# Optimization experiments

Measured on AMD Instinct MI355X. Metric: run time of the kernel, lower is better.

## Reference

```python
"""Hybrid YOCO-style decoder trunk: stick-breaking attention layer(s) followed by
dilated sliding-window attention layer(s) that all read one shared K/V.

Inputs:  x (BATCH, SEQ, D_MODEL) float32 plus learned parameters.
Output:  (BATCH, SEQ, D_MODEL) float32.
"""
import math
import jax, jax.numpy as jnp
from jax import lax

D_MODEL = 1024
BATCH = 16
SEQ = 2048
DEPTH = 2

N_HEADS = 16
HEAD_DIM = D_MODEL // N_HEADS
N_A_LAYERS = DEPTH // 2
N_B_LAYERS = DEPTH - N_A_LAYERS
Q_BLOCK = 128
DILATED_GROUPS = ((128, 1), (512, 4), (2048, 16))
N_GROUPS = len(DILATED_GROUPS)
NUM_BUCKETS = 32
MAX_DISTANCE = 2048
D_FF = -(-8 * D_MODEL // (3 * 256)) * 256
RMS_EPS = 1e-6
NEG_INF = -1e30


def rms_norm(x, g):
    xf = x.astype(jnp.float32)
    y = xf * lax.rsqrt(jnp.mean(xf * xf, axis=-1, keepdims=True) + RMS_EPS)
    return (y * g.astype(jnp.float32)).astype(x.dtype)


def swiglu(x, w_gate_up, w_down):
    gate, up = jnp.split(x @ w_gate_up, 2, axis=-1)
    return (jax.nn.silu(gate) * up) @ w_down


def stick_breaking_attention(q, k, v):
    """q,k,v: (B,H,S,dh). A[t,s] = beta_ts * prod_{s<j<t}(1-beta_tj), s<t, beta = sigmoid(q.k/sqrt(dh))."""
    b, h, s, dh = q.shape
    nb = s // Q_BLOCK
    scale = dh ** -0.5
    kf = k.astype(jnp.float32)
    vf = v.astype(jnp.float32)
    qb = q.reshape(b, h, nb, Q_BLOCK, dh).transpose(2, 0, 1, 3, 4)
    key_pos = jnp.arange(s)

    def one_block(args):
        q_blk, j = args
        z = jnp.einsum('bhqd,bhkd->bhqk', q_blk.astype(jnp.float32), kf) * scale
        q_pos = j * Q_BLOCK + jnp.arange(Q_BLOCK)
        strict = key_pos[None, :] < q_pos[:, None]
        log_stay = jnp.where(strict, jax.nn.log_sigmoid(-z), 0.0)
        after = jnp.concatenate([log_stay[..., 1:], jnp.zeros_like(log_stay[..., :1])], axis=-1)
        log_a = jax.nn.log_sigmoid(z) + lax.cumsum(after, axis=3, reverse=True)
        a = jnp.where(strict, jnp.exp(log_a), 0.0)
        return jnp.einsum('bhqk,bhkd->bhqd', a, vf)

    out = lax.map(one_block, (qb, jnp.arange(nb)))
    return out.transpose(1, 2, 0, 3, 4).reshape(b, h, s, dh).astype(q.dtype)


def mixer_a(xn, w_qkv, w_o):
    b, s, _ = xn.shape
    qkv = (xn @ w_qkv).reshape(b, s, 3, N_HEADS, HEAD_DIM)
    q = qkv[:, :, 0].transpose(0, 2, 1, 3)
    k = qkv[:, :, 1].transpose(0, 2, 1, 3)
    v = qkv[:, :, 2].transpose(0, 2, 1, 3)
    o = stick_breaking_attention(q, k, v)
    return o.transpose(0, 2, 1, 3).reshape(b, s, D_MODEL) @ w_o


def to_strided_blocks(t, dilation):
    """(B,S,H,dh) -> (B,d,H,nb,BLK,dh): residue class r holds positions r, r+d, r+2d, ..."""
    b, s, h, dh = t.shape
    L = s // dilation
    nb = -(-L // Q_BLOCK)
    t = t.reshape(b, L, dilation, h, dh).transpose(0, 2, 3, 1, 4)
    t = jnp.pad(t, ((0, 0), (0, 0), (0, 0), (0, nb * Q_BLOCK - L), (0, 0)))
    return t.reshape(b, dilation, h, nb, Q_BLOCK, dh)


def banded_keys(kb):
    """(B,d,H,nb,BLK,dh) -> (B,d,H,nb,2*BLK,dh): previous block followed by current block."""
    prev = jnp.concatenate([jnp.zeros_like(kb[:, :, :, :1]), kb[:, :, :, :-1]], axis=3)
    return jnp.concatenate([prev, kb], axis=4)


def from_strided_blocks(t, s):
    """(B,d,H,nb,BLK,...) -> (B,S,H,...)."""
    b, d, h, nb, blk = t.shape[:5]
    rest = t.shape[5:]
    L = s // d
    t = t.reshape((b, d, h, nb * blk) + rest)[:, :, :, :L]
    t = jnp.moveaxis(t, 3, 1)
    return t.reshape((b, s, h) + rest)


def relative_bucket(distance):
    """T5 unidirectional bucketing of non-negative token distance into NUM_BUCKETS."""
    max_exact = NUM_BUCKETS // 2
    n = jnp.maximum(distance, 0)
    large = max_exact + (jnp.log(jnp.maximum(n, 1).astype(jnp.float32) / max_exact)
                         / math.log(MAX_DISTANCE / max_exact)
                         * (NUM_BUCKETS - max_exact)).astype(jnp.int32)
    large = jnp.minimum(large, NUM_BUCKETS - 1)
    return jnp.where(n < max_exact, n, large)


def dilated_group_attention(qb, kk, vv, rel_bias, window, dilation):
    """qb: (B,d,H,nb,BLK,dh); kk,vv: (B,d,H,nb,2BLK,dh). Returns output and log-denominator."""
    nb = qb.shape[3]
    w_sub = window // dilation
    scale = HEAD_DIM ** -0.5
    i = jnp.arange(Q_BLOCK)[:, None]
    m = jnp.arange(2 * Q_BLOCK)[None, :]
    rel = Q_BLOCK + i - m
    band = (rel >= 0) & (rel <= w_sub)
    blk = jnp.arange(nb)[:, None, None]
    valid = band[None] & (blk * Q_BLOCK - Q_BLOCK + m[None] >= 0)
    bias = rel_bias[relative_bucket(rel * dilation)]
    bias = jnp.transpose(bias, (2, 0, 1))[:, None].astype(jnp.float32)
    s = jnp.einsum('brhnqd,brhnkd->brhnqk', qb.astype(jnp.float32), kk.astype(jnp.float32)) * scale + bias
    s = jnp.where(valid, s, NEG_INF)
    lse = jax.nn.logsumexp(s, axis=-1)
    p = jnp.exp(s - lse[..., None])
    o = jnp.einsum('brhnqk,brhnkd->brhnqd', p, vv.astype(jnp.float32))
    return o, lse


def shared_kv_from(x, g_kv, w_kv):
    """One K/V for every B layer: per dilation group, strided-gathered banded keys/values."""
    b, s, _ = x.shape
    kv = (rms_norm(x, g_kv) @ w_kv).reshape(b, s, N_GROUPS, 2, N_HEADS, HEAD_DIM)
    out = []
    for g, (_, dilation) in enumerate(DILATED_GROUPS):
        out.append(banded_keys(to_strided_blocks(kv[:, :, g, 0], dilation)))
        out.append(banded_keys(to_strided_blocks(kv[:, :, g, 1], dilation)))
    return out


def mixer_b(xn, shared_kv, w_q, w_o, rel_bias):
    b, s, _ = xn.shape
    q = (xn @ w_q).reshape(b, s, N_GROUPS, N_HEADS, HEAD_DIM)
    outs, lses = [], []
    for g, (window, dilation) in enumerate(DILATED_GROUPS):
        qb = to_strided_blocks(q[:, :, g], dilation)
        o, lse = dilated_group_attention(qb, shared_kv[2 * g], shared_kv[2 * g + 1], rel_bias, window, dilation)
        outs.append(from_strided_blocks(o, s))
        lses.append(from_strided_blocks(lse, s))
    o = jnp.stack(outs, axis=0)
    lse = jnp.stack(lses, axis=0)
    wts = jax.nn.softmax(lse, axis=0)
    o = jnp.sum(wts[..., None] * o, axis=0)
    return o.reshape(b, s, D_MODEL).astype(xn.dtype) @ w_o


def setup_inputs(seed: int = 0) -> dict:
    key = jax.random.key(seed)
    ks = jax.random.split(key, 12)
    f32 = jnp.float32
    d = D_MODEL
    x = jax.random.normal(ks[0], (BATCH, SEQ, d), f32)
    norm_gains = 1.0 + 0.1 * jax.random.normal(ks[1], (DEPTH, 4, d), f32)
    w_qkv_a = jax.random.normal(ks[2], (N_A_LAYERS, d, 3 * d), f32) * d ** -0.5
    w_o_a = jax.random.normal(ks[3], (N_A_LAYERS, d, d), f32) * d ** -0.5
    g_kv = 1.0 + 0.1 * jax.random.normal(ks[4], (d,), f32)
    w_kv_b = jax.random.normal(ks[5], (d, N_GROUPS * 2 * d), f32) * d ** -0.5
    w_q_b = jax.random.normal(ks[6], (N_B_LAYERS, d, N_GROUPS * d), f32) * d ** -0.5
    w_o_b = jax.random.normal(ks[7], (N_B_LAYERS, d, d), f32) * d ** -0.5
    rel_bias = 0.5 * jax.random.normal(ks[8], (NUM_BUCKETS, N_HEADS), f32)
    w_gate_up = jax.random.normal(ks[9], (DEPTH, d, 2 * D_FF), f32) * d ** -0.5
    w_down = jax.random.normal(ks[10], (DEPTH, D_FF, d), f32) * D_FF ** -0.5
    return {"x": x, "norm_gains": norm_gains, "w_qkv_a": w_qkv_a, "w_o_a": w_o_a,
            "g_kv": g_kv, "w_kv_b": w_kv_b, "w_q_b": w_q_b, "w_o_b": w_o_b,
            "rel_bias": rel_bias, "w_gate_up": w_gate_up, "w_down": w_down}


def reference(x, norm_gains, w_qkv_a, w_o_a, g_kv, w_kv_b, w_q_b, w_o_b, rel_bias, w_gate_up, w_down):
    shared_kv = None
    for layer in range(DEPTH):
        g = norm_gains[layer]
        h = rms_norm(x, g[0])
        if layer < N_A_LAYERS:
            h = mixer_a(h, w_qkv_a[layer], w_o_a[layer])
        else:
            if layer == N_A_LAYERS:
                shared_kv = shared_kv_from(x, g_kv, w_kv_b)
            j = layer - N_A_LAYERS
            h = mixer_b(h, shared_kv, w_q_b[j], w_o_b[j], rel_bias)
        x = x + rms_norm(h, g[1])
        h = swiglu(rms_norm(x, g[2]), w_gate_up[layer], w_down[layer])
        x = x + rms_norm(h, g[3])
    return x
```

## Files before the change

### kernel.hip

```cpp
#include <hip/hip_runtime.h>
#include <hip/hip_cooperative_groups.h>
#include <cstdio>
#include <cstdint>
namespace cg = cooperative_groups;
namespace pg8 {
#define PG8_LAS __attribute__((address_space(3)))
typedef unsigned short bf16_t;
typedef short bf16x8 __attribute__((ext_vector_type(8)));
typedef float f32x4 __attribute__((ext_vector_type(4)));
typedef unsigned u32x4 __attribute__((ext_vector_type(4)));
constexpr int BM = 256, BK = 64, HALF = 128, HTB = HALF * BK * 2  , STAGE_BYTES = 8 * HTB, NXCD = 8, WGM = 8;

__host__ __device__ __forceinline__ int lds_byte(int r, int c) { const int st = (r >> 4) * 2 + (c >> 5), rr = r & 15, cc = c & 31, ob = rr * 64 + cc * 2; return st * 1024 + (ob ^ (((ob >> 9) & 1) << 5)); }
__host__ __device__ __forceinline__ void stage_rc(int b, int& R, int& C) { const int st = b / 1024, sb = b % 1024, swz = sb ^ (((sb >> 9) & 1) << 5); R = (st >> 1) * 16 + swz / 64; C = (st & 1) * 32 + (swz % 64) / 2; }
__host__ __device__ __forceinline__ int perm32(int rho) { const int n = rho >> 4, i = rho & 15; return 8 * (i >> 2) + 4 * n + (i & 3); }

struct Unit { int pm, pn; };
struct Gemm { const bf16_t* A; const bf16_t* Bt; int M, N, K; };

struct StaticOrder {
    int nM, nN, nwg, G, c;
    __host__ __device__ void init(int M, int N, int G_, int c_) { nM = M / BM; nN = N / BM; nwg = nM * nN; G = G_; c = c_; }
    __host__ __device__ bool next(int i, Unit& u) const {
        const long L = (long)i * G + c; if (L >= nwg) return false;
        int wgid = (int)L; { const int q = nwg / NXCD, r = nwg % NXCD, xcd = wgid % NXCD, off = wgid / NXCD; wgid = (xcd < r ? xcd * (q + 1) : r * (q + 1) + (xcd - r) * q) + off; }
        const int nig = WGM * nN, gid = wgid / nig, fm = gid * WGM, gsz = (nM - fm) < WGM ? (nM - fm) : WGM;
        u.pm = fm + ((wgid % nig) % gsz); u.pn = (wgid % nig) / gsz; return true;
    }
    __device__ __forceinline__ void a_ready(const Unit&) const {}
    __device__ __forceinline__ void done(const Unit&) const {}
};


typedef float f32x2_t __attribute__((ext_vector_type(2))); typedef __bf16 bf16x2_t __attribute__((ext_vector_type(2)));
__device__ __forceinline__ unsigned cvtpk(float lo, float hi) { f32x2_t v = {lo, hi}; bf16x2_t b = __builtin_convertvector(v, bf16x2_t); return __builtin_bit_cast(unsigned, b); }

struct EpiStore {
    static constexpr bool PERM = true, AFTER_DRAIN = false;
    bf16_t* O; int ldc;
    __device__ __forceinline__ void operator()(const f32x4 (&acc)[2][2][4][2], const Unit& u, int wr, int wc, int fr, int fq) const {
        const int row0 = u.pm * BM + wr * 64 + fr; const int col0 = u.pn * BM + wc * 32 + 8 * fq;
#pragma unroll
        for (int ai = 0; ai < 2; ++ai)
#pragma unroll
            for (int m = 0; m < 4; ++m) { bf16_t* rowp = O + (size_t)(row0 + ai * HALF + m * 16) * ldc + col0;
#pragma unroll
                for (int bj = 0; bj < 2; ++bj) { const f32x4 v0 = acc[ai][bj][m][0], v1 = acc[ai][bj][m][1];
                    u32x4 w; w.x = cvtpk(v0[0], v0[1]); w.y = cvtpk(v0[2], v0[3]); w.z = cvtpk(v1[0], v1[1]); w.w = cvtpk(v1[2], v1[3]);
                    *(u32x4*)(rowp + bj * HALF) = w; } }
    }
};
struct EpiSwiglu {
    static constexpr bool PERM = true, AFTER_DRAIN = false;
    bf16_t* O; int ldc;
    __device__ __forceinline__ float act(float g, float u) const { const float e = __builtin_amdgcn_exp2f(-1.4426950408889634f * g); return g * u * __builtin_amdgcn_rcpf(1.0f + e); }
    __device__ __forceinline__ void operator()(const f32x4 (&acc)[2][2][4][2], const Unit& u, int wr, int wc, int fr, int fq) const {
        const int row0 = u.pm * BM + wr * 64 + fr; const int col0 = u.pn * HALF + wc * 32 + 8 * fq;
#pragma unroll
        for (int ai = 0; ai < 2; ++ai)
#pragma unroll
            for (int m = 0; m < 4; ++m) { bf16_t* rowp = O + (size_t)(row0 + ai * HALF + m * 16) * ldc + col0;
                const f32x4 g0 = acc[ai][0][m][0], g1 = acc[ai][0][m][1], u0 = acc[ai][1][m][0], u1 = acc[ai][1][m][1];
                u32x4 w; w.x = cvtpk(act(g0[0], u0[0]), act(g0[1], u0[1])); w.y = cvtpk(act(g0[2], u0[2]), act(g0[3], u0[3]));
                w.z = cvtpk(act(g1[0], u1[0]), act(g1[1], u1[1])); w.w = cvtpk(act(g1[2], u1[2]), act(g1[3], u1[3]));
                *(u32x4*)rowp = w; }
    }
};

template <class Epi, class Sched, bool ALIGN_EPI = false, bool SP2 = false>
__device__ __forceinline__ void gemm_phase(PG8_LAS unsigned char* lds, const Gemm g, const Sched& S, const Epi& E) {
    const int tid = threadIdx.x, wid = __builtin_amdgcn_readfirstlane(tid >> 6), lane = tid & 63, wr = wid >> 2, wc = wid & 3, fr = lane & 15, fq = lane >> 4;
    const int K = g.K, nt = K / BK;
    unsigned voffA, voffB;
    { int R, C; stage_rc(tid * 16, R, C); const int Rb = Epi::PERM ? ((R & ~31) + perm32(R & 31)) : R;
        voffA = (unsigned)(R * K + C) * 2u; voffB = (unsigned)(Rb * K + C) * 2u; }
    const size_t rstep = (size_t)64 * K * 2;
    const size_t kstep = (size_t)(BK * 2);
    const size_t hstep = (size_t)HALF * K * 2;
    const size_t tstep = 2 * hstep;
    const unsigned ldsw = (unsigned)wid * 1024u;
    const int aoff = lds_byte(wr * 64 + fr, fq * 8), boff = lds_byte(wc * 32 + fr, fq * 8);
#define PG8_SA(b, h) (((b) * 2 + (h)) * HTB)
#define PG8_SB(b, h) ((4 + (b) * 2 + (h)) * HTB)
#define PG8_STAGE(bufoff, gbase, voff) do { _Pragma("unroll") for (int _i = 0; _i < 2; ++_i) \
        __builtin_amdgcn_global_load_lds((const unsigned*)((const char*)(gbase) + _i * rstep + (voff)), (PG8_LAS unsigned*)(lds + (bufoff) + ldsw + _i * 8192), 16, 0, 0); } while (0)
#define PG8_LDA(dst, b, h) do { _Pragma("unroll") for (int m = 0; m < 4; ++m) _Pragma("unroll") for (int k = 0; k < 2; ++k) dst[m][k] = *(const PG8_LAS bf16x8*)(lds + PG8_SA(b, h) + aoff + m * 2048 + k * 1024); } while (0)
#define PG8_LDB(dst, b, h) do { _Pragma("unroll") for (int n = 0; n < 2; ++n) _Pragma("unroll") for (int k = 0; k < 2; ++k) dst[n][k] = *(const PG8_LAS bf16x8*)(lds + PG8_SB(b, h) + boff + n * 2048 + k * 1024); } while (0)
#define PG8_MMA(ai, bj, At, Bt) do { __builtin_amdgcn_s_setprio(1); _Pragma("unroll") for (int m = 0; m < 4; ++m) _Pragma("unroll") for (int n = 0; n < 2; ++n) _Pragma("unroll") for (int k = 0; k < 2; ++k) \
        acc[ai][bj][m][n] = __builtin_amdgcn_mfma_f32_16x16x32_bf16(Bt[n][k], At[m][k], acc[ai][bj][m][n], 0, 0, 0); __builtin_amdgcn_s_setprio(0); } while (0)
#define PG8_WAIT_V(n) asm volatile("s_waitcnt vmcnt(" #n ")" ::: "memory")
#define PG8_WAIT_L(n) asm volatile("s_waitcnt lgkmcnt(" #n ")" ::: "memory")
#define PG8_BAR __builtin_amdgcn_s_barrier()
#define PG8_SCHED __builtin_amdgcn_sched_barrier(0)
    Unit cur, nxt; int ui = 0;
    if (!S.next(0, cur)) return;
    f32x4 acc[2][2][4][2];
#pragma unroll
    for (int a = 0; a < 2; ++a)
#pragma unroll
        for (int b = 0; b < 2; ++b)
// ... 25 lines not shown
            const char* a1 = cA + (size_t)(t + 1) * kstep;
            const char* a2 = last ? nA : cA + (size_t)(t + 2) * kstep; const char* b2 = last ? nB : cB + (size_t)(t + 2) * kstep;
            const char* a3 = a2 + kstep; const char* b3 = b2 + kstep;
            if (last && has_next) S.a_ready(nxt);
            if constexpr (SP2) {
            PG8_LDB(B0, 0, 0); PG8_LDB(B1, 0, 1); PG8_SCHED; PG8_LDA(At, 0, 0); PG8_STAGE(PG8_SA(1, 1), a1 + hstep, voffA);
            PG8_WAIT_V(8); PG8_WAIT_L(0); PG8_BAR; PG8_MMA(0, 0, At, B0); PG8_MMA(0, 1, At, B1); PG8_BAR; PG8_SCHED;
            PG8_LDA(At, 0, 1); PG8_STAGE(PG8_SB(0, 0), b2, voffB); PG8_STAGE(PG8_SB(0, 1), b2 + hstep, voffB); PG8_STAGE(PG8_SA(0, 0), a2, voffA);
            PG8_WAIT_V(8); PG8_WAIT_L(0); PG8_BAR; PG8_MMA(1, 0, At, B0); PG8_MMA(1, 1, At, B1); PG8_BAR; PG8_SCHED;
            PG8_LDB(B0, 1, 0); PG8_LDB(B1, 1, 1); PG8_SCHED; PG8_LDA(At, 1, 0); PG8_STAGE(PG8_SA(0, 1), a2 + hstep, voffA);
            PG8_WAIT_V(8); PG8_WAIT_L(0); PG8_BAR; PG8_MMA(0, 0, At, B0); PG8_MMA(0, 1, At, B1); PG8_BAR; PG8_SCHED;
            PG8_LDA(At, 1, 1); PG8_STAGE(PG8_SB(1, 0), b3, voffB); PG8_STAGE(PG8_SB(1, 1), b3 + hstep, voffB); PG8_STAGE(PG8_SA(1, 0), a3, voffA);
            PG8_WAIT_V(8); PG8_WAIT_L(0); PG8_BAR; PG8_MMA(1, 0, At, B0); PG8_MMA(1, 1, At, B1); PG8_BAR; PG8_SCHED;
            } else {
            PG8_LDB(B0, 0, 0); PG8_SCHED; PG8_LDA(At, 0, 0); PG8_STAGE(PG8_SA(1, 1), a1 + hstep, voffA);
            PG8_WAIT_L(8); PG8_BAR; PG8_WAIT_L(0); PG8_MMA(0, 0, At, B0); PG8_BAR; PG8_SCHED;
            PG8_LDB(B1, 0, 1); PG8_STAGE(PG8_SB(0, 0), b2, voffB);
            PG8_BAR; PG8_WAIT_L(0); PG8_MMA(0, 1, At, B1); PG8_BAR;
            PG8_LDA(At, 0, 1); PG8_STAGE(PG8_SA(0, 0), a2, voffA);
            PG8_BAR; PG8_WAIT_L(0); PG8_MMA(1, 0, At, B0); PG8_BAR; PG8_SCHED;
            PG8_STAGE(PG8_SB(0, 1), b2 + hstep, voffB);
            PG8_WAIT_V(6); PG8_BAR; PG8_MMA(1, 1, At, B1); PG8_BAR;
            PG8_LDB(B0, 1, 0); PG8_SCHED; PG8_LDA(At, 1, 0); PG8_STAGE(PG8_SA(0, 1), a2 + hstep, voffA);
            PG8_WAIT_L(8); PG8_BAR; PG8_WAIT_L(0); PG8_MMA(0, 0, At, B0); PG8_BAR; PG8_SCHED;
            PG8_LDB(B1, 1, 1); PG8_STAGE(PG8_SB(1, 0), b3, voffB);
            PG8_BAR; PG8_WAIT_L(0); PG8_MMA(0, 1, At, B1); PG8_BAR;
            PG8_LDA(At, 1, 1); PG8_STAGE(PG8_SA(1, 0), a3, voffA);
            PG8_BAR; PG8_WAIT_L(0); PG8_MMA(1, 0, At, B0); PG8_BAR; PG8_SCHED;
            PG8_STAGE(PG8_SB(1, 1), b3 + hstep, voffB);
            PG8_WAIT_V(6); PG8_BAR; PG8_MMA(1, 1, At, B1); PG8_BAR;
            }
        }
        if constexpr (ALIGN_EPI) { if (wr == 0) PG8_BAR; }
        if constexpr (!Epi::AFTER_DRAIN) { E(acc, cur, wr, wc, fr, fq); S.done(cur); }
        if (!has_next) break;
#pragma unroll
        for (int a = 0; a < 2; ++a)
#pragma unroll
            for (int b = 0; b < 2; ++b)
#pragma unroll
                for (int m = 0; m < 4; ++m)
#pragma unroll
                    for (int n = 0; n < 2; ++n) acc[a][b][m][n] = (f32x4){0.f, 0.f, 0.f, 0.f};
        cur = nxt; cA = nA; cB = nB; ++ui;
        if constexpr (ALIGN_EPI) { if (wr == 1) PG8_BAR; }
    }
    PG8_WAIT_V(0);
    if constexpr (!ALIGN_EPI) { if (wr == 0) PG8_BAR; }
    PG8_BAR;
    if constexpr (Epi::AFTER_DRAIN) { E.fused(acc, cur, wr, wc, fr, fq, lds, wid, lane); S.done(cur); }
#undef PG8_SA
#undef PG8_SB
#undef PG8_STAGE
#undef PG8_LDA
#undef PG8_LDB
#undef PG8_MMA
#undef PG8_WAIT_V
#undef PG8_WAIT_L
#undef PG8_BAR
#undef PG8_SCHED
}
}

#define LAS __attribute__((address_space(3)))
typedef pg8::bf16_t bf16_t; typedef pg8::bf16x8 bf16x8; typedef pg8::f32x4 f32x4; typedef pg8::u32x4 u32x4;
typedef float f32x16 __attribute__((ext_vector_type(16)));
typedef unsigned u32x2 __attribute__((ext_vector_type(2)));
typedef short v4i16_t __attribute__((ext_vector_type(4)));
using pg8::cvtpk;

constexpr int BATCH = 16, SEQ = 2048, DM = 1024, NH = 16, HD = 64, DFF = 2816, MROWS = BATCH * SEQ;
constexpr float RMS_EPS = 1e-6f;
constexpr float LOG2E = 1.4426950408889634f;
constexpr float QSCALE = 0.125f * LOG2E;
constexpr size_t MiB = 1u << 20;
constexpr size_t WS_WQKVA = 1 * MiB, WS_WOA = 7 * MiB, WS_WGU0 = 9 * MiB, WS_WD0 = 20 * MiB, WS_WB = 26 * MiB  , WS_WOB = 44 * MiB,
                 WS_WGU1 = 46 * MiB, WS_WD1 = 57 * MiB, WS_BIAS = 63 * MiB, WS_XN = 65 * MiB, WS_QKV = 129 * MiB, WS_ACT = 129 * MiB  ,
                 WS_OB = 321 * MiB, WS_H = 385 * MiB, WS_LSE0 = 449 * MiB, WS_LSE1 = 451 * MiB, WS_END = 453 * MiB;
constexpr int LDS_BYTES = 155648;

struct Params { const float *x, *gains, *w_qkv_a, *w_o_a, *g_kv, *w_kv_b, *w_q_b, *w_o_b, *rel_bias, *w_gu, *w_down; float* out; unsigned char* ws; };

#define LDS_WAIT() asm volatile("s_waitcnt lgkmcnt(0)" ::: "memory")
__device__ __forceinline__ float wave_sum(float v) {
#pragma unroll
    for (int o = 1; o < 64; o <<= 1) v += __shfl_xor(v, o);
    return v;
}
__device__ __forceinline__ int crow(int r, int hi) { return (r & 3) + 8 * (r >> 2) + 4 * hi; }
__device__ __forceinline__ float bf_lo(unsigned w) { return __uint_as_float(w << 16); }
__device__ __forceinline__ float bf_hi(unsigned w) { return __uint_as_float(w & 0xffff0000u); }

__device__ __forceinline__ void conv_item(const float* __restrict__ W, int ldw, int col, int K, const float* __restrict__ gain, float scale, bf16_t* WT, int drow, LAS float* scr, int kb, int lane) {
    const int k0 = 64 * kb;
#pragma unroll 8
    for (int i = 0; i < 32; ++i) { const int kk = 2 * i + (lane >> 5); const float v = W[(size_t)(k0 + kk) * ldw + col + (lane & 31)];
        const float gs = gain ? gain[k0 + kk] * scale : scale; scr[kk * 33 + (lane & 31)] = v * gs; }
    LDS_WAIT();
    const int c = lane & 7;
#pragma unroll
    for (int j = 0; j < 4; ++j) { const int n = (lane >> 3) + 8 * j; const LAS float* s = scr + (8 * c) * 33 + n;
        u32x4 o; o.x = cvtpk(s[0 * 33], s[1 * 33]); o.y = cvtpk(s[2 * 33], s[3 * 33]); o.z = cvtpk(s[4 * 33], s[5 * 33]); o.w = cvtpk(s[6 * 33], s[7 * 33]);
        *(u32x4*)(WT + (size_t)(drow + n) * K + k0 + 8 * c) = o; }
    LDS_WAIT();
}
template <int MODE> __device__ __forceinline__ void conv_seg(const float* src, int ld, int col0, int ncols, int K, const float* gain, float scale, bf16_t* dst, int drow0,
                                                             LAS float* scr, int gw, int NGW, int& off, int lane) {
    const int nblk = ncols >> 5, items = nblk * (K >> 6);
    int it0 = gw - (off % NGW); if (it0 < 0) it0 += NGW; off += items;
    for (int it = it0; it < items; it += NGW) {
        const int kb = it / nblk, nb = it - kb * nblk, c = 32 * nb; int drow;
        if (MODE == 1) { const int upf = c >= DFF ? 1 : 0, cc = c - upf * DFF; drow = 256 * (cc >> 7) + 128 * upf + (cc & 127); } else drow = drow0 + c;
        conv_item(src, ld, col0 + c, K, gain, scale, dst, drow, scr, kb, lane);
    }
}
__device__ __forceinline__ void norm_row_bf16(const float* xrow, bf16_t* orow, int lane) {
    const f32x4* xr = (const f32x4*)xrow + lane;
    f32x4 v[4]; float s = 0.f;
#pragma unroll
    for (int j = 0; j < 4; ++j) { v[j] = xr[64 * j]; s += (v[j].x * v[j].x + v[j].y * v[j].y) + (v[j].z * v[j].z + v[j].w * v[j].w); }
    const float r = 1.0f / sqrtf(wave_sum(s) * (1.f / DM) + RMS_EPS);
    u32x2* o8 = (u32x2*)orow + lane;
#pragma unroll
    for (int j = 0; j < 4; ++j) { u32x2 w; w.x = cvtpk(v[j].x * r, v[j].y * r); w.y = cvtpk(v[j].z * r, v[j].w * r); o8[64 * j] = w; }
}
__device__ __forceinline__ void prologue(const Params& P, LAS unsigned char* lds, int tid, int lane, int wave) {
    LAS float* scr = (LAS float*)(lds + wave * 16384);
    const int G = gridDim.x, gw = blockIdx.x * 8 + wave, NGW = G * 8;
    unsigned char* ws = P.ws; int off = 0;
    const float* g00 = P.gains + 0 * DM; const float* g02 = P.gains + 2 * DM; const float* g10 = P.gains + 4 * DM; const float* g12 = P.gains + 6 * DM;
    conv_seg<0>(P.w_qkv_a, 3072, 0, 1024, 1024, g00, QSCALE, (bf16_t*)(ws + WS_WQKVA), 0, scr, gw, NGW, off, lane);
    conv_seg<0>(P.w_qkv_a, 3072, 1024, 2048, 1024, g00, 1.0f, (bf16_t*)(ws + WS_WQKVA), 1024, scr, gw, NGW, off, lane);
    conv_seg<0>(P.w_o_a, 1024, 0, 1024, 1024, nullptr, 1.0f, (bf16_t*)(ws + WS_WOA), 0, scr, gw, NGW, off, lane);
    conv_seg<1>(P.w_gu, 2 * DFF, 0, 2 * DFF, 1024, g02, 1.0f, (bf16_t*)(ws + WS_WGU0), 0, scr, gw, NGW, off, lane);
    conv_seg<0>(P.w_down, 1024, 0, 1024, DFF, nullptr, 1.0f, (bf16_t*)(ws + WS_WD0), 0, scr, gw, NGW, off, lane);
    for (int g = 0; g < 3; ++g) {
        bf16_t* wb = (bf16_t*)(ws + WS_WB + (size_t)g * 6 * MiB);
        conv_seg<0>(P.w_q_b, 3072, 1024 * g, 1024, 1024, g10, QSCALE, wb, 0, scr, gw, NGW, off, lane);
        conv_seg<0>(P.w_kv_b, 6144, 2048 * g, 2048, 1024, P.g_kv, 1.0f, wb, 1024, scr, gw, NGW, off, lane);
    }
    conv_seg<0>(P.w_o_b, 1024, 0, 1024, 1024, nullptr, 1.0f, (bf16_t*)(ws + WS_WOB), 0, scr, gw, NGW, off, lane);
    conv_seg<1>(P.w_gu + (size_t)DM * 2 * DFF, 2 * DFF, 0, 2 * DFF, 1024, g12, 1.0f, (bf16_t*)(ws + WS_WGU1), 0, scr, gw, NGW, off, lane);
    conv_seg<0>(P.w_down + (size_t)DFF * DM, 1024, 0, 1024, DFF, nullptr, 1.0f, (bf16_t*)(ws + WS_WD1), 0, scr, gw, NGW, off, lane);
    bf16_t* XN = (bf16_t*)(ws + WS_XN);
    for (int m = gw; m < MROWS; m += NGW) norm_row_bf16(P.x + (size_t)m * DM, XN + (size_t)m * DM, lane);
    float* BT = (float*)(ws + WS_BIAS);
    for (int idx = blockIdx.x * 512 + tid; idx < 3 * 16 * 192; idx += G * 512) {
        const int g = idx / 3072, rem = idx - g * 3072, h = rem / 192, e = rem - h * 192, rel = e - 32; float v = 0.f;
        if (rel >= 0 && rel <= 128) { const int dl = (g == 0) ? 1 : ((g == 1) ? 4 : 16); const int n = rel * dl; int bk;
            if (n < 16) bk = n;
            else { bk = 16 + (n >= 22) + (n >= 30) + (n >= 40) + (n >= 54) + (n >= 73) + (n >= 99) + (n >= 134) + (n >= 182) + (n >= 246) + (n >= 332) + (n >= 450) + (n >= 609) + (n >= 825) + (n >= 1117) + (n >= 1513); }
            v = P.rel_bias[bk * 16 + h] * LOG2E; }
        BT[idx] = v;
    }
}

__device__ __forceinline__ void norm_res_phase(const bf16_t* H, const float* gain, const float* Xin, float* Xout, bf16_t* XN, int lane, int wave) {
    const int gw = blockIdx.x * 8 + wave, NGW = gridDim.x * 8;
    f32x4 gv[4];
#pragma unroll
    for (int j = 0; j < 4; ++j) gv[j] = *((const f32x4*)gain + lane + 64 * j);
    for (int m = gw; m < MROWS; m += NGW) {
        const u32x2* hp = (const u32x2*)(H + (size_t)m * DM) + lane;
        const f32x4* xp = (const f32x4*)(Xin + (size_t)m * DM) + lane;
        f32x4 hv[4], xv[4]; float ss = 0.f;
#pragma unroll
        for (int j = 0; j < 4; ++j) { const u32x2 w = hp[64 * j]; xv[j] = xp[64 * j]; hv[j] = (f32x4){bf_lo(w.x), bf_hi(w.x), bf_lo(w.y), bf_hi(w.y)};
            ss += (hv[j].x * hv[j].x + hv[j].y * hv[j].y) + (hv[j].z * hv[j].z + hv[j].w * hv[j].w); }
        const float r = 1.0f / sqrtf(wave_sum(ss) * (1.f / DM) + RMS_EPS);
        float s2 = 0.f; f32x4* op = (f32x4*)(Xout + (size_t)m * DM) + lane;
#pragma unroll
        for (int j = 0; j < 4; ++j) { xv[j] = xv[j] + hv[j] * r * gv[j]; op[64 * j] = xv[j];
            s2 += (xv[j].x * xv[j].x + xv[j].y * xv[j].y) + (xv[j].z * xv[j].z + xv[j].w * xv[j].w); }
        if (XN) { const float r2 = 1.0f / sqrtf(wave_sum(s2) * (1.f / DM) + RMS_EPS); u32x2* o8 = (u32x2*)(XN + (size_t)m * DM) + lane;
#pragma unroll
            for (int j = 0; j < 4; ++j) { u32x2 w; w.x = cvtpk(xv[j].x * r2, xv[j].y * r2); w.y = cvtpk(xv[j].z * r2, xv[j].w * r2); o8[64 * j] = w; } }
    }
}

__device__ __forceinline__ bf16x8 vfrag(const LAS unsigned char* p) {
    const v4i16_t lo = __builtin_amdgcn_ds_read_tr16_b64_v4i16((LAS v4i16_t*)p);
    const v4i16_t hi = __builtin_amdgcn_ds_read_tr16_b64_v4i16((LAS v4i16_t*)(p + 512));
    return (bf16x8){lo[0], lo[1], lo[2], lo[3], hi[0], hi[1], hi[2], hi[3]};
}
__device__ __forceinline__ bf16x8 pack8(const float* a) {
    u32x4 w; w.x = cvtpk(a[0], a[1]); w.y = cvtpk(a[2], a[3]); w.z = cvtpk(a[4], a[5]); w.w = cvtpk(a[6], a[7]); return __builtin_bit_cast(bf16x8, w);
}

template <bool MASK> __device__ __forceinline__ void sb_subtile(const LAS unsigned char* kbuf, const LAS unsigned char* vbuf  , int sub, const bf16x8 (&qf)[4], const int (&kaddr)[4],
                                                                float& carry, f32x16 (&o)[2], int r32, int hh) {
    f32x16 S = {};
#pragma unroll
    for (int dk = 0; dk < 4; ++dk) { const bf16x8 kf = *(const LAS bf16x8*)(kbuf + kaddr[dk] + sub * 512); S = __builtin_amdgcn_mfma_f32_32x32x16_bf16(kf, qf[dk], S, 0, 0, 0); }
    float p[16];
#pragma unroll
    for (int r = 0; r < 16; ++r) { const float u = __builtin_amdgcn_exp2f(S[r]); float wv = __builtin_amdgcn_rcpf(1.0f + u);
        if (MASK) wv = (crow(r, hh) < r32) ? wv : 1.0f; p[r] = wv; }
    float go[4], t[4];
#pragma unroll
    for (int i = 0; i < 4; ++i) { p[4 * i + 2] *= p[4 * i + 3]; p[4 * i + 1] *= p[4 * i + 2]; p[4 * i] *= p[4 * i + 1];
        const auto rr = __builtin_amdgcn_permlane32_swap(__float_as_uint(p[4 * i]), __float_as_uint(p[4 * i]), false, false);
        go[i] = __uint_as_float(rr[1]); t[i] = __uint_as_float(rr[0]) * __uint_as_float(rr[1]); }
    const float R2 = t[3], R1 = t[3] * t[2], R0 = R1 * t[1];
    float E[4];
    E[3] = carry * (hh ? 1.0f : go[3]); E[2] = carry * R2 * (hh ? 1.0f : go[2]); E[1] = carry * R1 * (hh ? 1.0f : go[1]); E[0] = carry * R0 * (hh ? 1.0f : go[0]);
    carry = carry * R0 * t[0];
    float A[16];
#pragma unroll
    for (int i = 0; i < 4; ++i) { const float I3 = E[i] * p[4 * i + 3], I2 = E[i] * p[4 * i + 2], I1 = E[i] * p[4 * i + 1], I0 = E[i] * p[4 * i];
// ... 230 lines not shown
            asm volatile("s_waitcnt vmcnt(0)" ::: "memory");
            const unsigned og = xb_add(&bar[XB_TOP], 1u);
            const unsigned tg = og / nx;
            if (og + 1u == (tg + 1u) * nx) xb_add(&bar[XB_TOPGEN], 1u);
            else XB_SPIN(xb_ld(&bar[XB_TOPGEN]) == tg, bar);
            __builtin_amdgcn_fence(__ATOMIC_ACQUIRE, "agent");
            xb_add(&bar[XB_XGEN(bx)], 1u);
            asm volatile("s_waitcnt vmcnt(0)" ::: "memory");
        } else {
            XB_SPIN(xb_ld(&bar[XB_XGEN(bx)]) == gen, bar);
            __builtin_amdgcn_fence(__ATOMIC_ACQUIRE, "agent");
            asm volatile("s_waitcnt vmcnt(0)" ::: "memory");
        }
    }
    __syncthreads();
}

constexpr int PROBE_BAR = 0;
constexpr int PROBE_DUP = -1;
enum { K_PRO = 0, K_GS, K_GW, K_NR, K_AA, K_AB0, K_AB1, K_AB2 };
__global__ void __launch_bounds__(512, 2) yoco_fwd(Params P) {
    extern __shared__ __attribute__((aligned(16))) unsigned char lds_raw[];
    LAS unsigned char* lds = (LAS unsigned char*)lds_raw;
    cg::grid_group grid = cg::this_grid();
    volatile LAS unsigned* xst = (volatile LAS unsigned*)(lds + LDS_BYTES - 16);
    if (threadIdx.x < 4) xst[threadIdx.x] = 0u;
    __syncthreads();
    XcdBarrier xb = xcd_barrier_post((unsigned*)P.ws, xst);
    grid.sync();
#define PH_BEGIN() int tid = threadIdx.x; asm volatile("" : "+v"(tid)); const int lane = tid & 63, wid = __builtin_amdgcn_readfirstlane(tid >> 6); \
        unsigned char* ws = P.ws; asm volatile("" : "+s"(ws)); (void)lane; (void)wid;
#define BARRIER() do { for (int k_ = 0; k_ < 1 + PROBE_BAR; ++k_) xcd_barrier(xb); } while (0)
#define REPS(ph) for (int rep_ = 0; rep_ < ((PROBE_DUP == (ph)) ? 2 : 1); ++rep_)
#define PH_GS(ph, AOFF, BOFF, N_, K_, OOFF) { PH_BEGIN(); REPS(ph) { pg8::Gemm g{(const bf16_t*)(ws + (AOFF)), (const bf16_t*)(ws + (BOFF)), MROWS, N_, K_}; pg8::StaticOrder S; S.init(MROWS, N_, (int)gridDim.x, (int)blockIdx.x); \
        pg8::EpiStore E{(bf16_t*)(ws + (OOFF)), N_}; pg8::gemm_phase<pg8::EpiStore, pg8::StaticOrder, true, true>(lds, g, S, E); } } BARRIER();
#define PH_GW(ph, BOFF) { PH_BEGIN(); REPS(ph) { pg8::Gemm g{(const bf16_t*)(ws + WS_XN), (const bf16_t*)(ws + (BOFF)), MROWS, 2 * DFF, DM}; pg8::StaticOrder S; S.init(MROWS, 2 * DFF, (int)gridDim.x, (int)blockIdx.x); \
        pg8::EpiSwiglu E{(bf16_t*)(ws + WS_ACT), DFF}; pg8::gemm_phase<pg8::EpiSwiglu, pg8::StaticOrder, true, true>(lds, g, S, E); } } BARRIER();
#define PH_NR(ph, GI, XIN, XNO) { PH_BEGIN(); REPS(ph) { norm_res_phase((const bf16_t*)(ws + WS_H), P.gains + (GI) * DM, XIN, P.out, XNO, lane, wid); } }
    { PH_BEGIN(); REPS(0) { prologue(P, lds, tid, lane, wid); } } BARRIER();
    PH_GS(1, WS_XN, WS_WQKVA, 3072, 1024, WS_QKV)
    { PH_BEGIN(); REPS(2) { attnA_phase(lds, (const bf16_t*)(ws + WS_QKV), (bf16_t*)(ws + WS_OB), tid, lane, wid); } } BARRIER();
    PH_GS(3, WS_OB, WS_WOA, 1024, 1024, WS_H)
    PH_NR(4, 1, P.x, (bf16_t*)(ws + WS_XN)) BARRIER();
    PH_GW(5, WS_WGU0)
    PH_GS(6, WS_ACT, WS_WD0, 1024, DFF, WS_H)
    PH_NR(7, 3, P.out, (bf16_t*)(ws + WS_XN)) BARRIER();
    PH_GS(8, WS_XN, WS_WB, 3072, 1024, WS_QKV)
    { PH_BEGIN(); REPS(9) { attnB_phase<1, false>(lds, (const bf16_t*)(ws + WS_QKV), (bf16_t*)(ws + WS_OB), (float*)(ws + WS_LSE0), (const float*)(ws + WS_BIAS), nullptr, nullptr, nullptr, tid, lane, wid); } } BARRIER();
    PH_GS(10, WS_XN, WS_WB + 6 * MiB, 3072, 1024, WS_QKV)
    { PH_BEGIN(); REPS(11) { attnB_phase<4, false>(lds, (const bf16_t*)(ws + WS_QKV), (bf16_t*)(ws + WS_H), (float*)(ws + WS_LSE1), (const float*)(ws + WS_BIAS) + 3072, nullptr, nullptr, nullptr, tid, lane, wid); } } BARRIER();
    PH_GS(12, WS_XN, WS_WB + 12 * MiB, 3072, 1024, WS_QKV)
    { PH_BEGIN(); attnB_phase<16, true>(lds, (const bf16_t*)(ws + WS_QKV), (bf16_t*)(ws + WS_OB), nullptr, (const float*)(ws + WS_BIAS) + 6144, (const bf16_t*)(ws + WS_H), (const float*)(ws + WS_LSE0), (const float*)(ws + WS_LSE1), tid, lane, wid); } BARRIER();
    PH_GS(14, WS_OB, WS_WOB, 1024, 1024, WS_H)
    PH_NR(15, 5, P.out, (bf16_t*)(ws + WS_XN)) BARRIER();
    PH_GW(16, WS_WGU1)
    PH_GS(17, WS_ACT, WS_WD1, 1024, DFF, WS_H)
    PH_NR(18, 7, P.out, (bf16_t*)nullptr)
}

extern "C" void kernel_launch(void* const* d_in, const int* in_sizes, int n_in, void* d_out, int out_size, void* d_ws, size_t ws_size, hipStream_t stream) {
    static int grid = 0;
    if (grid == 0) {
        if (n_in != 11 || out_size != MROWS * DM || ws_size < WS_END) { fprintf(stderr, "kernel_launch: unexpected shapes (n_in %d, out %d, ws %zu)\n", n_in, out_size, ws_size); grid = -1; return; }
        int dev = 0, cus = 0, per_cu = 0;
        (void)hipGetDevice(&dev); (void)hipDeviceGetAttribute(&cus, hipDeviceAttributeMultiprocessorCount, dev);
        if (hipFuncSetAttribute((const void*)yoco_fwd, hipFuncAttributeMaxDynamicSharedMemorySize, LDS_BYTES) != hipSuccess) { fprintf(stderr, "kernel_launch: hipFuncSetAttribute failed\n"); grid = -1; return; }
        if (hipOccupancyMaxActiveBlocksPerMultiprocessor(&per_cu, (const void*)yoco_fwd, 512, LDS_BYTES) != hipSuccess || per_cu < 1) { fprintf(stderr, "kernel_launch: occupancy query failed (%d)\n", per_cu); per_cu = 1; }
        (void)hipGetLastError();
        grid = cus * per_cu;
        if (grid <= 0) grid = 256;
    }
    if (grid < 0) return;
    if (hipMemsetAsync(d_ws, 0, 16384, stream) != hipSuccess) { fprintf(stderr, "kernel_launch: memset failed\n"); return; }
    Params p{};
    p.x = (const float*)d_in[0]; p.gains = (const float*)d_in[1]; p.w_qkv_a = (const float*)d_in[2]; p.w_o_a = (const float*)d_in[3]; p.g_kv = (const float*)d_in[4];
    p.w_kv_b = (const float*)d_in[5]; p.w_q_b = (const float*)d_in[6]; p.w_o_b = (const float*)d_in[7]; p.rel_bias = (const float*)d_in[8]; p.w_gu = (const float*)d_in[9]; p.w_down = (const float*)d_in[10];
    p.out = (float*)d_out; p.ws = (unsigned char*)d_ws;
    void* args[] = {&p};
    const hipError_t e = hipLaunchCooperativeKernel((const void*)yoco_fwd, dim3(grid), dim3(512), args, LDS_BYTES, stream);
    if (e != hipSuccess) fprintf(stderr, "kernel_launch: cooperative launch failed: %s (grid %d)\n", hipGetErrorString(e), grid);
}
```

Measured before the change: 2.578 ms.

## Carry bf16 residual stream and defer RMS row scale into GEMM epilogues

```diff
diff --git a/kernel.hip b/kernel.hip
--- a/kernel.hip
+++ b/kernel.hip
@@ -36,36 +36,37 @@
 __device__ __forceinline__ unsigned cvtpk(float lo, float hi) { f32x2_t v = {lo, hi}; bf16x2_t b = __builtin_convertvector(v, bf16x2_t); return __builtin_bit_cast(unsigned, b); }
 
 struct EpiStore {
-    static constexpr bool PERM = true, AFTER_DRAIN = false;
-    bf16_t* O; int ldc;
+    static constexpr bool PERM = true, AFTER_DRAIN = false, FUSED = false;
+    bf16_t* O; int ldc; const float* rs;
     __device__ __forceinline__ void operator()(const f32x4 (&acc)[2][2][4][2], const Unit& u, int wr, int wc, int fr, int fq) const {
         const int row0 = u.pm * BM + wr * 64 + fr; const int col0 = u.pn * BM + wc * 32 + 8 * fq;
 #pragma unroll
         for (int ai = 0; ai < 2; ++ai)
 #pragma unroll
-            for (int m = 0; m < 4; ++m) { bf16_t* rowp = O + (size_t)(row0 + ai * HALF + m * 16) * ldc + col0;
-#pragma unroll
-                for (int bj = 0; bj < 2; ++bj) { const f32x4 v0 = acc[ai][bj][m][0], v1 = acc[ai][bj][m][1];
+            for (int m = 0; m < 4; ++m) { bf16_t* rowp = O + (size_t)(row0 + ai * HALF + m * 16) * ldc + col0; const float sc = rs ? rs[row0 + ai * HALF + m * 16] : 1.0f;
+#pragma unroll
+                for (int bj = 0; bj < 2; ++bj) { const f32x4 v0 = acc[ai][bj][m][0] * sc, v1 = acc[ai][bj][m][1] * sc;
                     u32x4 w; w.x = cvtpk(v0[0], v0[1]); w.y = cvtpk(v0[2], v0[3]); w.z = cvtpk(v1[0], v1[1]); w.w = cvtpk(v1[2], v1[3]);
                     *(u32x4*)(rowp + bj * HALF) = w; } }
     }
 };
 struct EpiSwiglu {
-    static constexpr bool PERM = true, AFTER_DRAIN = false;
-    bf16_t* O; int ldc;
+    static constexpr bool PERM = true, AFTER_DRAIN = false, FUSED = false;
+    bf16_t* O; int ldc; const float* rs;
     __device__ __forceinline__ float act(float g, float u) const { const float e = __builtin_amdgcn_exp2f(-1.4426950408889634f * g); return g * u * __builtin_amdgcn_rcpf(1.0f + e); }
     __device__ __forceinline__ void operator()(const f32x4 (&acc)[2][2][4][2], const Unit& u, int wr, int wc, int fr, int fq) const {
         const int row0 = u.pm * BM + wr * 64 + fr; const int col0 = u.pn * HALF + wc * 32 + 8 * fq;
 #pragma unroll
         for (int ai = 0; ai < 2; ++ai)
 #pragma unroll
-            for (int m = 0; m < 4; ++m) { bf16_t* rowp = O + (size_t)(row0 + ai * HALF + m * 16) * ldc + col0;
-                const f32x4 g0 = acc[ai][0][m][0], g1 = acc[ai][0][m][1], u0 = acc[ai][1][m][0], u1 = acc[ai][1][m][1];
+            for (int m = 0; m < 4; ++m) { bf16_t* rowp = O + (size_t)(row0 + ai * HALF + m * 16) * ldc + col0; const float sc = rs[row0 + ai * HALF + m * 16];
+                const f32x4 g0 = acc[ai][0][m][0] * sc, g1 = acc[ai][0][m][1] * sc, u0 = acc[ai][1][m][0] * sc, u1 = acc[ai][1][m][1] * sc;
                 u32x4 w; w.x = cvtpk(act(g0[0], u0[0]), act(g0[1], u0[1])); w.y = cvtpk(act(g0[2], u0[2]), act(g0[3], u0[3]));
                 w.z = cvtpk(act(g1[0], u1[0]), act(g1[1], u1[1])); w.w = cvtpk(act(g1[2], u1[2]), act(g1[3], u1[3]));
                 *(u32x4*)rowp = w; }
     }
 };
+
 
 template <class Epi, class Sched, bool ALIGN_EPI = false, bool SP2 = false>
 __device__ __forceinline__ void gemm_phase(PG8_LAS unsigned char* lds, const Gemm g, const Sched& S, const Epi& E) {
@@ -157,6 +158,7 @@
             }
         }
         if constexpr (ALIGN_EPI) { if (wr == 0) PG8_BAR; }
+        if constexpr (Epi::FUSED) { E.fused(acc, cur, wr, wc, fr, fq, lds + STAGE_BYTES, wid, lane); } else
         if constexpr (!Epi::AFTER_DRAIN) { E(acc, cur, wr, wc, fr, fq); S.done(cur); }
         if (!has_next) break;
 #pragma unroll
@@ -199,9 +201,10 @@
 constexpr float LOG2E = 1.4426950408889634f;
 constexpr float QSCALE = 0.125f * LOG2E;
 constexpr size_t MiB = 1u << 20;
+constexpr size_t WS_CNT = 16384  , WS_SLOT = 63 * MiB + 65536  ;
 constexpr size_t WS_WQKVA = 1 * MiB, WS_WOA = 7 * MiB, WS_WGU0 = 9 * MiB, WS_WD0 = 20 * MiB, WS_WB = 26 * MiB  , WS_WOB = 44 * MiB,
                  WS_WGU1 = 46 * MiB, WS_WD1 = 57 * MiB, WS_BIAS = 63 * MiB, WS_XN = 65 * MiB, WS_QKV = 129 * MiB, WS_ACT = 129 * MiB  ,
-                 WS_OB = 321 * MiB, WS_H = 385 * MiB, WS_LSE0 = 449 * MiB, WS_LSE1 = 451 * MiB, WS_END = 453 * MiB;
+                 WS_OB = 321 * MiB, WS_H = 385 * MiB, WS_LSE0 = 449 * MiB, WS_LSE1 = 451 * MiB, WS_RS = 453 * MiB  , WS_END = 454 * MiB;
 constexpr int LDS_BYTES = 155648;
 
 struct Params { const float *x, *gains, *w_qkv_a, *w_o_a, *g_kv, *w_kv_b, *w_q_b, *w_o_b, *rel_bias, *w_gu, *w_down; float* out; unsigned char* ws; };
@@ -217,10 +220,12 @@
 __device__ __forceinline__ float bf_hi(unsigned w) { return __uint_as_float(w & 0xffff0000u); }
 
 __device__ __forceinline__ void conv_item(const float* __restrict__ W, int ldw, int col, int K, const float* __restrict__ gain, float scale, bf16_t* WT, int drow, LAS float* scr, int kb, int lane) {
-    const int k0 = 64 * kb;
-#pragma unroll 8
-    for (int i = 0; i < 32; ++i) { const int kk = 2 * i + (lane >> 5); const float v = W[(size_t)(k0 + kk) * ldw + col + (lane & 31)];
-        const float gs = gain ? gain[k0 + kk] * scale : scale; scr[kk * 33 + (lane & 31)] = v * gs; }
+    const int k0 = 64 * kb, ks = lane >> 3, n4 = lane & 7;
+    f32x4 v[8]; float gs[8];
+#pragma unroll
+    for (int i = 0; i < 8; ++i) { const int kk = 8 * i + ks; v[i] = *(const f32x4*)(W + (size_t)(k0 + kk) * ldw + col + 4 * n4); gs[i] = gain ? gain[k0 + kk] * scale : scale; }
+#pragma unroll
+    for (int i = 0; i < 8; ++i) { const int kk = 8 * i + ks; LAS float* d = scr + kk * 33 + 4 * n4; d[0] = v[i].x * gs[i]; d[1] = v[i].y * gs[i]; d[2] = v[i].z * gs[i]; d[3] = v[i].w * gs[i]; }
     LDS_WAIT();
     const int c = lane & 7;
 #pragma unroll
@@ -239,15 +244,16 @@
         conv_item(src, ld, col0 + c, K, gain, scale, dst, drow, scr, kb, lane);
     }
 }
-__device__ __forceinline__ void norm_row_bf16(const float* xrow, bf16_t* orow, int lane) {
+__device__ __forceinline__ void norm_row_bf16(const float* xrow, bf16_t* orow, float* rs, int lane) {
     const f32x4* xr = (const f32x4*)xrow + lane;
     f32x4 v[4]; float s = 0.f;
 #pragma unroll
     for (int j = 0; j < 4; ++j) { v[j] = xr[64 * j]; s += (v[j].x * v[j].x + v[j].y * v[j].y) + (v[j].z * v[j].z + v[j].w * v[j].w); }
     const float r = 1.0f / sqrtf(wave_sum(s) * (1.f / DM) + RMS_EPS);
+    if (lane == 0) *rs = r;
     u32x2* o8 = (u32x2*)orow + lane;
 #pragma unroll
-    for (int j = 0; j < 4; ++j) { u32x2 w; w.x = cvtpk(v[j].x * r, v[j].y * r); w.y = cvtpk(v[j].z * r, v[j].w * r); o8[64 * j] = w; }
+    for (int j = 0; j < 4; ++j) { u32x2 w; w.x = cvtpk(v[j].x, v[j].y); w.y = cvtpk(v[j].z, v[j].w); o8[64 * j] = w; }
 }
 __device__ __forceinline__ void prologue(const Params& P, LAS unsigned char* lds, int tid, int lane, int wave) {
     LAS float* scr = (LAS float*)(lds + wave * 16384);
@@ -268,7 +274,7 @@
     conv_seg<1>(P.w_gu + (size_t)DM * 2 * DFF, 2 * DFF, 0, 2 * DFF, 1024, g12, 1.0f, (bf16_t*)(ws + WS_WGU1), 0, scr, gw, NGW, off, lane);
     conv_seg<0>(P.w_down + (size_t)DFF * DM, 1024, 0, 1024, DFF, nullptr, 1.0f, (bf16_t*)(ws + WS_WD1), 0, scr, gw, NGW, off, lane);
     bf16_t* XN = (bf16_t*)(ws + WS_XN);
-    for (int m = gw; m < MROWS; m += NGW) norm_row_bf16(P.x + (size_t)m * DM, XN + (size_t)m * DM, lane);
+    for (int m = gw; m < MROWS; m += NGW) norm_row_bf16(P.x + (size_t)m * DM, XN + (size_t)m * DM, (float*)(ws + WS_RS) + m, lane);
     float* BT = (float*)(ws + WS_BIAS);
     for (int idx = blockIdx.x * 512 + tid; idx < 3 * 16 * 192; idx += G * 512) {
         const int g = idx / 3072, rem = idx - g * 3072, h = rem / 192, e = rem - h * 192, rel = e - 32; float v = 0.f;
@@ -280,26 +286,30 @@
     }
 }
 
-__device__ __forceinline__ void norm_res_phase(const bf16_t* H, const float* gain, const float* Xin, float* Xout, bf16_t* XN, int lane, int wave) {
+template <bool XIN32, bool OUT32> __device__ __forceinline__ void norm_res_phase(const bf16_t* H, const float* gain, const float* Xin32, bf16_t* XB, float* RS, float* Out32, int lane, int wave) {
     const int gw = blockIdx.x * 8 + wave, NGW = gridDim.x * 8;
     f32x4 gv[4];
 #pragma unroll
     for (int j = 0; j < 4; ++j) gv[j] = *((const f32x4*)gain + lane + 64 * j);
     for (int m = gw; m < MROWS; m += NGW) {
         const u32x2* hp = (const u32x2*)(H + (size_t)m * DM) + lane;
-        const f32x4* xp = (const f32x4*)(Xin + (size_t)m * DM) + lane;
         f32x4 hv[4], xv[4]; float ss = 0.f;
 #pragma unroll
-        for (int j = 0; j < 4; ++j) { const u32x2 w = hp[64 * j]; xv[j] = xp[64 * j]; hv[j] = (f32x4){bf_lo(w.x), bf_hi(w.x), bf_lo(w.y), bf_hi(w.y)};
+        for (int j = 0; j < 4; ++j) { const u32x2 w = hp[64 * j]; hv[j] = (f32x4){bf_lo(w.x), bf_hi(w.x), bf_lo(w.y), bf_hi(w.y)};
+            if (XIN32) xv[j] = *((const f32x4*)(Xin32 + (size_t)m * DM) + lane + 64 * j);
+            else { const u32x2 xw = *((const u32x2*)(XB + (size_t)m * DM) + lane + 64 * j); xv[j] = (f32x4){bf_lo(xw.x), bf_hi(xw.x), bf_lo(xw.y), bf_hi(xw.y)}; }
             ss += (hv[j].x * hv[j].x + hv[j].y * hv[j].y) + (hv[j].z * hv[j].z + hv[j].w * hv[j].w); }
         const float r = 1.0f / sqrtf(wave_sum(ss) * (1.f / DM) + RMS_EPS);
-        float s2 = 0.f; f32x4* op = (f32x4*)(Xout + (size_t)m * DM) + lane;
-#pragma unroll
-        for (int j = 0; j < 4; ++j) { xv[j] = xv[j] + hv[j] * r * gv[j]; op[64 * j] = xv[j];
+        float s2 = 0.f;
+#pragma unroll
+        for (int j = 0; j < 4; ++j) { xv[j] = xv[j] + hv[j] * r * gv[j];
             s2 += (xv[j].x * xv[j].x + xv[j].y * xv[j].y) + (xv[j].z * xv[j].z + xv[j].w * xv[j].w); }
-        if (XN) { const float r2 = 1.0f / sqrtf(wave_sum(s2) * (1.f / DM) + RMS_EPS); u32x2* o8 = (u32x2*)(XN + (size_t)m * DM) + lane;
-#pragma unroll
-            for (int j = 0; j < 4; ++j) { u32x2 w; w.x = cvtpk(xv[j].x * r2, xv[j].y * r2); w.y = cvtpk(xv[j].z * r2, xv[j].w * r2); o8[64 * j] = w; } }
+        if (OUT32) { f32x4* op = (f32x4*)(Out32 + (size_t)m * DM) + lane;
+#pragma unroll
+            for (int j = 0; j < 4; ++j) op[64 * j] = xv[j]; }
+        else { const float r2 = 1.0f / sqrtf(wave_sum(s2) * (1.f / DM) + RMS_EPS); if (lane == 0) RS[m] = r2; u32x2* o8 = (u32x2*)(XB + (size_t)m * DM) + lane;
+#pragma unroll
+            for (int j = 0; j < 4; ++j) { u32x2 w; w.x = cvtpk(xv[j].x, xv[j].y); w.y = cvtpk(xv[j].z, xv[j].w); o8[64 * j] = w; } }
     }
 }
 
@@ -596,30 +606,32 @@
         unsigned char* ws = P.ws; asm volatile("" : "+s"(ws)); (void)lane; (void)wid;
 #define BARRIER() do { for (int k_ = 0; k_ < 1 + PROBE_BAR; ++k_) xcd_barrier(xb); } while (0)
 #define REPS(ph) for (int rep_ = 0; rep_ < ((PROBE_DUP == (ph)) ? 2 : 1); ++rep_)
-#define PH_GS(ph, AOFF, BOFF, N_, K_, OOFF) { PH_BEGIN(); REPS(ph) { pg8::Gemm g{(const bf16_t*)(ws + (AOFF)), (const bf16_t*)(ws + (BOFF)), MROWS, N_, K_}; pg8::StaticOrder S; S.init(MROWS, N_, (int)gridDim.x, (int)blockIdx.x); \
-        pg8::EpiStore E{(bf16_t*)(ws + (OOFF)), N_}; pg8::gemm_phase<pg8::EpiStore, pg8::StaticOrder, true, true>(lds, g, S, E); } } BARRIER();
+#define PH_GS(ph, AOFF, BOFF, N_, K_, OOFF, RSP) { PH_BEGIN(); REPS(ph) { pg8::Gemm g{(const bf16_t*)(ws + (AOFF)), (const bf16_t*)(ws + (BOFF)), MROWS, N_, K_}; pg8::StaticOrder S; S.init(MROWS, N_, (int)gridDim.x, (int)blockIdx.x); \
+        pg8::EpiStore E{(bf16_t*)(ws + (OOFF)), N_, RSP}; pg8::gemm_phase<pg8::EpiStore, pg8::StaticOrder, true, true>(lds, g, S, E); } } BARRIER();
 #define PH_GW(ph, BOFF) { PH_BEGIN(); REPS(ph) { pg8::Gemm g{(const bf16_t*)(ws + WS_XN), (const bf16_t*)(ws + (BOFF)), MROWS, 2 * DFF, DM}; pg8::StaticOrder S; S.init(MROWS, 2 * DFF, (int)gridDim.x, (int)blockIdx.x); \
-        pg8::EpiSwiglu E{(bf16_t*)(ws + WS_ACT), DFF}; pg8::gemm_phase<pg8::EpiSwiglu, pg8::StaticOrder, true, true>(lds, g, S, E); } } BARRIER();
-#define PH_NR(ph, GI, XIN, XNO) { PH_BEGIN(); REPS(ph) { norm_res_phase((const bf16_t*)(ws + WS_H), P.gains + (GI) * DM, XIN, P.out, XNO, lane, wid); } }
+        pg8::EpiSwiglu E{(bf16_t*)(ws + WS_ACT), DFF, (const float*)(ws + WS_RS)}; pg8::gemm_phase<pg8::EpiSwiglu, pg8::StaticOrder, true, true>(lds, g, S, E); } } BARRIER();
+#define PH_NR(XIN32, OUT32, GI) { PH_BEGIN(); norm_res_phase<XIN32, OUT32>((const bf16_t*)(ws + WS_H), P.gains + (GI) * DM, P.x, (bf16_t*)(ws + WS_XN), (float*)(ws + WS_RS), P.out, lane, wid); }
+#define RSV ((const float*)(ws + WS_RS))
+#define RS0 ((const float*)nullptr)
     { PH_BEGIN(); REPS(0) { prologue(P, lds, tid, lane, wid); } } BARRIER();
-    PH_GS(1, WS_XN, WS_WQKVA, 3072, 1024, WS_QKV)
+    PH_GS(1, WS_XN, WS_WQKVA, 3072, 1024, WS_QKV, RSV)
     { PH_BEGIN(); REPS(2) { attnA_phase(lds, (const bf16_t*)(ws + WS_QKV), (bf16_t*)(ws + WS_OB), tid, lane, wid); } } BARRIER();
-    PH_GS(3, WS_OB, WS_WOA, 1024, 1024, WS_H)
-    PH_NR(4, 1, P.x, (bf16_t*)(ws + WS_XN)) BARRIER();
+    PH_GS(3, WS_OB, WS_WOA, 1024, 1024, WS_H, RS0)
+    PH_NR(true, false, 1) BARRIER();
     PH_GW(5, WS_WGU0)
-    PH_GS(6, WS_ACT, WS_WD0, 1024, DFF, WS_H)
-    PH_NR(7, 3, P.out, (bf16_t*)(ws + WS_XN)) BARRIER();
-    PH_GS(8, WS_XN, WS_WB, 3072, 1024, WS_QKV)
+    PH_GS(6, WS_ACT, WS_WD0, 1024, DFF, WS_H, RS0)
+    PH_NR(false, false, 3) BARRIER();
+    PH_GS(8, WS_XN, WS_WB, 3072, 1024, WS_QKV, RSV)
     { PH_BEGIN(); REPS(9) { attnB_phase<1, false>(lds, (const bf16_t*)(ws + WS_QKV), (bf16_t*)(ws + WS_OB), (float*)(ws + WS_LSE0), (const float*)(ws + WS_BIAS), nullptr, nullptr, nullptr, tid, lane, wid); } } BARRIER();
-    PH_GS(10, WS_XN, WS_WB + 6 * MiB, 3072, 1024, WS_QKV)
+    PH_GS(10, WS_XN, WS_WB + 6 * MiB, 3072, 1024, WS_QKV, RSV)
     { PH_BEGIN(); REPS(11) { attnB_phase<4, false>(lds, (const bf16_t*)(ws + WS_QKV), (bf16_t*)(ws + WS_H), (float*)(ws + WS_LSE1), (const float*)(ws + WS_BIAS) + 3072, nullptr, nullptr, nullptr, tid, lane, wid); } } BARRIER();
-    PH_GS(12, WS_XN, WS_WB + 12 * MiB, 3072, 1024, WS_QKV)
+    PH_GS(12, WS_XN, WS_WB + 12 * MiB, 3072, 1024, WS_QKV, RSV)
     { PH_BEGIN(); attnB_phase<16, true>(lds, (const bf16_t*)(ws + WS_QKV), (bf16_t*)(ws + WS_OB), nullptr, (const float*)(ws + WS_BIAS) + 6144, (const bf16_t*)(ws + WS_H), (const float*)(ws + WS_LSE0), (const float*)(ws + WS_LSE1), tid, lane, wid); } BARRIER();
-    PH_GS(14, WS_OB, WS_WOB, 1024, 1024, WS_H)
-    PH_NR(15, 5, P.out, (bf16_t*)(ws + WS_XN)) BARRIER();
+    PH_GS(14, WS_OB, WS_WOB, 1024, 1024, WS_H, RS0)
+    PH_NR(false, false, 5) BARRIER();
     PH_GW(16, WS_WGU1)
-    PH_GS(17, WS_ACT, WS_WD1, 1024, DFF, WS_H)
-    PH_NR(18, 7, P.out, (bf16_t*)nullptr)
+    PH_GS(17, WS_ACT, WS_WD1, 1024, DFF, WS_H, RS0)
+    PH_NR(false, true, 7)
 }
 
 extern "C" void kernel_launch(void* const* d_in, const int* in_sizes, int n_in, void* d_out, int out_size, void* d_ws, size_t ws_size, hipStream_t stream) {
@@ -635,7 +647,7 @@
         if (grid <= 0) grid = 256;
     }
     if (grid < 0) return;
-    if (hipMemsetAsync(d_ws, 0, 16384, stream) != hipSuccess) { fprintf(stderr, "kernel_launch: memset failed\n"); return; }
+    if (hipMemsetAsync(d_ws, 0, 131072, stream) != hipSuccess) { fprintf(stderr, "kernel_launch: memset failed\n"); return; }
     Params p{};
     p.x = (const float*)d_in[0]; p.gains = (const float*)d_in[1]; p.w_qkv_a = (const float*)d_in[2]; p.w_o_a = (const float*)d_in[3]; p.g_kv = (const float*)d_in[4];
     p.w_kv_b = (const float*)d_in[5]; p.w_q_b = (const float*)d_in[6]; p.w_o_b = (const float*)d_in[7]; p.rel_bias = (const float*)d_in[8]; p.w_gu = (const float*)d_in[9]; p.w_down = (const float*)d_in[10];
```

After: 2.494 ms. -3.2%, faster.
